# Optimization experiments

Measured on AMD Instinct MI355X. Metric: run time of the kernel, lower is better.

## Reference

```python
import jax, jax.numpy as jnp
from jax import lax
import numpy as np

D_MODEL = 1024
BATCH = 16
SEQ = 4096
DEPTH = 2

N_EVEN = (DEPTH + 1) // 2
N_ODD = DEPTH // 2

HGRN_KDIM = 128
HGRN_WIDTH = D_MODEL // 2
HGRN_HEADS = HGRN_WIDTH // HGRN_KDIM
HGRN_VDIM = HGRN_WIDTH // HGRN_HEADS
HGRN_CHUNK = 64

FOX_HDIM = 64
FOX_WIDTH = D_MODEL // 2
FOX_HEADS = FOX_WIDTH // FOX_HDIM
FOX_BLOCK = 128

MIX_WIDTH = HGRN_WIDTH + FOX_WIDTH
AB_IN = 4 * HGRN_WIDTH + 4 * FOX_WIDTH + FOX_HEADS

RWKV_HDIM = 64
RWKV_HEADS = D_MODEL // RWKV_HDIM
DECAY_LORA = 64
AAA_LORA = 64
GATE_LORA = 128

D_FF = 4 * D_MODEL

RMS_EPS = 1e-6
GN_EPS = 64e-5


def rmsnorm(x, g, eps=RMS_EPS):
    xf = x.astype(jnp.float32)
    y = xf * lax.rsqrt(jnp.mean(xf * xf, axis=-1, keepdims=True) + eps)
    return (y * g.astype(jnp.float32)).astype(x.dtype)


def hgrn2_chunkwise(q, k, v, log_f):
    B, S, H, DK = q.shape
    DV = v.shape[-1]
    C = HGRN_CHUNK
    NC = S // C

    def to_chunks(t):
        return t.astype(jnp.float32).reshape(B, NC, C, H, t.shape[-1]).transpose(1, 0, 3, 2, 4)

    qc, kc, vc, gc = to_chunks(q), to_chunks(k), to_chunks(v), to_chunks(log_f)
    causal = jnp.tril(jnp.ones((C, C), dtype=bool))[:, :, None]

    def step(state, inp):
        qb, kb, vb, gb = inp
        b = jnp.cumsum(gb, axis=2)
        diff = b[:, :, :, None, :] - b[:, :, None, :, :]
        decay = jnp.exp(jnp.where(causal, diff, -jnp.inf))
        scores = jnp.einsum('bhtd,bhtsd,bhsd->bhts', qb, decay, kb)
        o = (jnp.einsum('bhts,bhsv->bhtv', scores, vb)
             + jnp.einsum('bhtd,bhdv->bhtv', qb * jnp.exp(b), state))
        b_last = b[:, :, -1:, :]
        state = (state * jnp.exp(b_last[:, :, 0, :])[..., None]
                 + jnp.einsum('bhsd,bhsv->bhdv', kb * jnp.exp(b_last - b), vb))
        return state, o

    s0 = jnp.zeros((B, H, DK, DV), jnp.float32)
    _, o = lax.scan(step, s0, (qc, kc, vc, gc))
    return o.transpose(1, 0, 3, 2, 4).reshape(B, S, H, DV)


def fox_attention(q, k, v, log_f):
    B, S, H, Dh = q.shape
    scale = Dh ** -0.5
    c = jnp.cumsum(log_f.astype(jnp.float32), axis=1).transpose(0, 2, 1)
    qh = q.transpose(0, 2, 1, 3)
    kh = k.transpose(0, 2, 1, 3)
    vh = v.transpose(0, 2, 1, 3)
    q_idx = jnp.arange(FOX_BLOCK)
    outs = []
    for i in range(S // FOX_BLOCK):
        q0 = i * FOX_BLOCK
        kv_len = q0 + FOX_BLOCK
        qb = qh[:, :, q0:kv_len]
        kb = kh[:, :, :kv_len]
        vb = vh[:, :, :kv_len]
        logits = (jnp.einsum('bhqd,bhkd->bhqk', qb, kb).astype(jnp.float32) * scale
                  + c[:, :, q0:kv_len, None] - c[:, :, None, :kv_len])
        mask = (q0 + q_idx)[:, None] >= jnp.arange(kv_len)[None, :]
        p = jax.nn.softmax(jnp.where(mask, logits, -jnp.inf), axis=-1)
        outs.append(jnp.einsum('bhqk,bhkd->bhqd', p.astype(vb.dtype), vb))
    return jnp.concatenate(outs, axis=2).transpose(0, 2, 1, 3)


def hgrn_fox_mixer(h, w_in, lb, hgrn_norm_g, fox_fb, fox_q_g, fox_k_g, w_out):
    B, S, _ = h.shape
    proj = h @ w_in
    sizes = [HGRN_WIDTH] * 4 + [FOX_WIDTH] * 4
    splits = np.cumsum(sizes).tolist()
    a_q, a_f, a_i, a_g, b_q, b_k, b_v, b_g, b_f = jnp.split(proj, splits, axis=-1)

    lbf = lb.astype(jnp.float32)
    f = lbf + (1.0 - lbf) * jax.nn.sigmoid(a_f.astype(jnp.float32))
    hd = (B, S, HGRN_HEADS, HGRN_KDIM)
    o_a = hgrn2_chunkwise(jax.nn.silu(a_q).reshape(hd), (1.0 - f).reshape(hd),
                          a_i.reshape(B, S, HGRN_HEADS, HGRN_VDIM), jnp.log(f).reshape(hd))
    o_a = rmsnorm(o_a, hgrn_norm_g.reshape(HGRN_HEADS, HGRN_VDIM))
    o_a = o_a * jax.nn.silu(a_g.astype(jnp.float32)).reshape(B, S, HGRN_HEADS, HGRN_VDIM)

    fd = (B, S, FOX_HEADS, FOX_HDIM)
    q = rmsnorm(b_q.reshape(fd), fox_q_g)
    k = rmsnorm(b_k.reshape(fd), fox_k_g)
    log_fg = jax.nn.log_sigmoid((b_f + fox_fb).astype(jnp.float32))
    o_b = fox_attention(q, k, b_v.reshape(fd), log_fg)
    o_b = o_b * jax.nn.sigmoid(b_g).reshape(fd)

    y = jnp.concatenate([o_a.reshape(B, S, HGRN_WIDTH).astype(h.dtype),
                         o_b.reshape(B, S, FOX_WIDTH).astype(h.dtype)], axis=-1)
    return y @ w_out


def wkv7_scan(r, w, k, v, a, b):
    B, S, H, N = r.shape

    def step(state, inp):
        r_t, w_t, k_t, v_t, a_t, b_t = inp
        sa = jnp.einsum('bhvk,bhk->bhv', state, a_t)
        state = (state * w_t[:, :, None, :] + sa[..., None] * b_t[:, :, None, :]
                 + v_t[..., None] * k_t[:, :, None, :])
        return state, jnp.einsum('bhvk,bhk->bhv', state, r_t)

    xs = tuple(t.astype(jnp.float32).transpose(1, 0, 2, 3) for t in (r, w, k, v, a, b))
    s0 = jnp.zeros((B, H, N, N), jnp.float32)
    _, y = lax.scan(step, s0, xs)
    return y.transpose(1, 0, 2, 3)


def rwkv7_mixer(h, mu, w_rkv, w0, w1, w2, a0, a1, a2, g1, g2, k_k, k_a, r_k, lnx_g, lnx_b, w_o):
    B, S, D = h.shape
    H, N = RWKV_HEADS, RWKV_HDIM
    xx = jnp.pad(h, ((0, 0), (1, 0), (0, 0)))[:, :-1] - h
    mixed = h[:, :, None, :] + xx[:, :, None, :] * mu
    xr, xw, xk, xv, xa, xg = [mixed[:, :, i] for i in range(6)]

    r = xr @ w_rkv[0]
    k = xk @ w_rkv[1]
    v = xv @ w_rkv[2]
    w_log = -jax.nn.softplus(-(w0 + jnp.tanh(xw @ w1) @ w2).astype(jnp.float32)) - 0.5
    decay = jnp.exp(-jnp.exp(w_log))
    a = jax.nn.sigmoid((a0 + (xa @ a1) @ a2).astype(jnp.float32))
    g = jax.nn.sigmoid(xg @ g1) @ g2

    hs = (B, S, H, N)
    kk = (k * k_k).astype(jnp.float32).reshape(hs)
    kk = kk * lax.rsqrt(jnp.maximum(jnp.sum(kk * kk, axis=-1, keepdims=True), 1e-24))
    k = k.astype(jnp.float32) * (1.0 + (a - 1.0) * k_a.astype(jnp.float32))
    r4, k4, v4 = r.astype(jnp.float32).reshape(hs), k.reshape(hs), v.astype(jnp.float32).reshape(hs)
    a4 = a.reshape(hs)

    y = wkv7_scan(r4, decay.reshape(hs), k4, v4, -kk, kk * a4)
    mean = jnp.mean(y, axis=-1, keepdims=True)
    var = jnp.mean(jnp.square(y - mean), axis=-1, keepdims=True)
    y = ((y - mean) * lax.rsqrt(var + GN_EPS)).reshape(B, S, D) * lnx_g + lnx_b
    bonus = jnp.sum(r4 * k4 * r_k.astype(jnp.float32), axis=-1, keepdims=True) * v4
    y = y + bonus.reshape(B, S, D)
    return (y * g).astype(h.dtype) @ w_o


def sqrelu_mlp(h, w_up, w_down):
    return jnp.square(jax.nn.relu(h @ w_up)) @ w_down


def setup_inputs(seed: int = 0) -> dict:
    key = jax.random.key(seed)
    ks = iter(jax.random.split(key, 40))
    D = D_MODEL

    def nrm(shape, scale):
        return jax.random.normal(next(ks), shape, jnp.float32) * scale

    def unif(shape, lo, hi):
        return jax.random.uniform(next(ks), shape, jnp.float32, lo, hi)

    return {
        "x": nrm((BATCH, SEQ, D), 1.0),
        "norm_mix_g": 1.0 + nrm((DEPTH, D), 0.02),
        "norm_ffn_g": 1.0 + nrm((DEPTH, D), 0.02),
        "ab_w_in": nrm((N_EVEN, D, AB_IN), D ** -0.5),
        "hgrn_lower_bounds": nrm((DEPTH + 1, HGRN_WIDTH), 0.1),
        "hgrn_norm_g": 1.0 + nrm((N_EVEN, HGRN_WIDTH), 0.02),
        "fox_forget_bias": 2.0 + nrm((N_EVEN, FOX_HEADS), 0.1),
        "fox_q_norm_g": 1.0 + nrm((N_EVEN, FOX_HDIM), 0.02),
        "fox_k_norm_g": 1.0 + nrm((N_EVEN, FOX_HDIM), 0.02),
        "ab_w_out": nrm((N_EVEN, MIX_WIDTH, D), MIX_WIDTH ** -0.5),
        "rwkv_mu": unif((N_ODD, 6, D), 0.0, 1.0),
        "rwkv_w_rkv": nrm((N_ODD, 3, D, D), D ** -0.5),
        "rwkv_w0": nrm((N_ODD, D), 0.5),
        "rwkv_w1": nrm((N_ODD, D, DECAY_LORA), D ** -0.5),
        "rwkv_w2": nrm((N_ODD, DECAY_LORA, D), 0.1 * DECAY_LORA ** -0.5),
        "rwkv_a0": nrm((N_ODD, D), 0.1),
        "rwkv_a1": nrm((N_ODD, D, AAA_LORA), D ** -0.5),
        "rwkv_a2": nrm((N_ODD, AAA_LORA, D), 0.1 * AAA_LORA ** -0.5),
        "rwkv_g1": nrm((N_ODD, D, GATE_LORA), D ** -0.5),
        "rwkv_g2": nrm((N_ODD, GATE_LORA, D), GATE_LORA ** -0.5),
        "rwkv_k_k": 0.85 + nrm((N_ODD, D), 0.02),
        "rwkv_k_a": 1.0 + nrm((N_ODD, D), 0.02),
        "rwkv_r_k": nrm((N_ODD, RWKV_HEADS, RWKV_HDIM), 0.1),
        "rwkv_lnx_g": 1.0 + nrm((N_ODD, D), 0.02),
        "rwkv_lnx_b": nrm((N_ODD, D), 0.02),
        "rwkv_w_o": nrm((N_ODD, D, D), D ** -0.5),
        "mlp_w_up": nrm((DEPTH, D, D_FF), D ** -0.5),
        "mlp_w_down": nrm((DEPTH, D_FF, D), D_FF ** -0.5),
    }


def reference(x, norm_mix_g, norm_ffn_g, ab_w_in, hgrn_lower_bounds, hgrn_norm_g,
              fox_forget_bias, fox_q_norm_g, fox_k_norm_g, ab_w_out, rwkv_mu, rwkv_w_rkv,
              rwkv_w0, rwkv_w1, rwkv_w2, rwkv_a0, rwkv_a1, rwkv_a2, rwkv_g1, rwkv_g2,
              rwkv_k_k, rwkv_k_a, rwkv_r_k, rwkv_lnx_g, rwkv_lnx_b, rwkv_w_o,
              mlp_w_up, mlp_w_down):
    lb_all = jnp.cumsum(jax.nn.softmax(hgrn_lower_bounds.astype(jnp.float32), axis=0), axis=0)
    h = x
    for layer in range(DEPTH):
        j = layer // 2
        hn = rmsnorm(h, norm_mix_g[layer])
        if layer % 2 == 0:
            mix = hgrn_fox_mixer(hn, ab_w_in[j], lb_all[layer], hgrn_norm_g[j],
                                 fox_forget_bias[j], fox_q_norm_g[j], fox_k_norm_g[j],
                                 ab_w_out[j])
        else:
            mix = rwkv7_mixer(hn, rwkv_mu[j], rwkv_w_rkv[j], rwkv_w0[j], rwkv_w1[j],
                              rwkv_w2[j], rwkv_a0[j], rwkv_a1[j], rwkv_a2[j], rwkv_g1[j],
                              rwkv_g2[j], rwkv_k_k[j], rwkv_k_a[j], rwkv_r_k[j],
                              rwkv_lnx_g[j], rwkv_lnx_b[j], rwkv_w_o[j])
        h = h + mix
        h = h + sqrelu_mlp(rmsnorm(h, norm_ffn_g[layer]), mlp_w_up[layer], mlp_w_down[layer])
    return h
```

## Files before the change

kernel.hip:

```cpp
#include <hip/hip_runtime.h>
#include <hip/hip_cooperative_groups.h>
#include <hip/hip_bf16.h>
#include <cstdio>
#include <cstdint>
#include <cmath>
namespace cg = cooperative_groups;

namespace pg8 {
#define PG8_LAS __attribute__((address_space(3)))
typedef unsigned short bf16_t;
typedef short bf16x8 __attribute__((ext_vector_type(8)));
typedef float f32x4 __attribute__((ext_vector_type(4)));
typedef unsigned u32x4 __attribute__((ext_vector_type(4)));
constexpr int BM = 256, BK = 64, HALF = 128, HTB = HALF * BK * 2  , STAGE_BYTES = 8 * HTB, NXCD = 8, WGM = 8;

__host__ __device__ __forceinline__ int lds_byte(int r, int c) { const int st = (r >> 4) * 2 + (c >> 5), rr = r & 15, cc = c & 31, ob = rr * 64 + cc * 2; return st * 1024 + (ob ^ (((ob >> 9) & 1) << 5)); }
__host__ __device__ __forceinline__ void stage_rc(int b, int& R, int& C) { const int st = b / 1024, sb = b % 1024, swz = sb ^ (((sb >> 9) & 1) << 5); R = (st >> 1) * 16 + swz / 64; C = (st & 1) * 32 + (swz % 64) / 2; }
__host__ __device__ __forceinline__ int perm32(int rho) { const int n = rho >> 4, i = rho & 15; return 8 * (i >> 2) + 4 * n + (i & 3); }

struct Unit { int pm, pn; };
struct Gemm { const bf16_t* A; const bf16_t* Bt; int M, N, K, lda, amode; };
__device__ __forceinline__ const char* a_base(const Gemm& g, const Unit& u) {
    if (g.amode == 1) return (const char*)g.A + (size_t)((u.pm >> 4) * 4097 + 1 + (u.pm & 15) * 256) * g.lda * 2;
    if (g.amode == 3) return (const char*)g.A + (size_t)(u.pn >> 2) * ((size_t)65536 * 1024 * 2) + (size_t)u.pm * 256 * g.lda * 2;
// ... 322 lines not shown
    if(GK){DMA_K((t)+3,sl_cur);} if(GV){DMA_V((t)+1,sl_next);} \
    CMASK(C0,C1,t); \
    { float a=MX3(C0[0],C0[1],C1[0]),b=MX3(C0[2],C0[3],C1[1]); a=MX3(a,C1[2],C1[3]); \
      _Pragma("unroll") for(int r=4;r<16;r+=4){a=MX3(a,C0[r],C0[r+1]);b=MX3(b,C0[r+2],C0[r+3]);a=MX3(a,C1[r],C1[r+1]);b=MX3(b,C1[r+2],C1[r+3]);} \
      float rm=__builtin_fmaxf(a,b); { auto rr=__builtin_amdgcn_permlane32_swap(__float_as_uint(rm),__float_as_uint(rm),false,false); rm=__builtin_fmaxf(__uint_as_float(rr[0]),__uint_as_float(rr[1])); } \
      resc=false; \
      if(__builtin_expect(__any(rm>(float)THRL),0)){ const float dl=__builtin_fmaxf(rm,0.f); mhat+=dl; \
        _Pragma("unroll") for(int r=0;r<16;++r){C0[r]-=dl;C1[r]-=dl;} \
        const float f=__builtin_amdgcn_exp2f(-dl); l_reg*=f; if(hi==0)wsf[r32]=f; resc=true; } } \
    SBAR(); \
    GAPB(o[0]=__builtin_amdgcn_mfma_f32_32x32x16_bf16(PAF(0),VFR(0),o[0],0,0,0), C0,0); \
    GAPB(o[1]=__builtin_amdgcn_mfma_f32_32x32x16_bf16(PAF(0),VFR(4),o[1],0,0,0), C0,4); \
    KRD(GL,0); GAPB(o[0]=__builtin_amdgcn_mfma_f32_32x32x16_bf16(PAF(1),VFR(1),o[0],0,0,0), C0,8); \
    KRD(GL,1); GAPB(o[1]=__builtin_amdgcn_mfma_f32_32x32x16_bf16(PAF(1),VFR(5),o[1],0,0,0), C0,12); \
    KRD(GL,2); GAPB(o[0]=__builtin_amdgcn_mfma_f32_32x32x16_bf16(PAF(2),VFR(2),o[0],0,0,0), C1,0); \
    KRD(GL,3); GAPB(o[1]=__builtin_amdgcn_mfma_f32_32x32x16_bf16(PAF(2),VFR(6),o[1],0,0,0), C1,4); \
    GAPB(o[0]=__builtin_amdgcn_mfma_f32_32x32x16_bf16(PAF(3),VFR(3),o[0],0,0,0), C1,8); \
    GAPB(o[1]=__builtin_amdgcn_mfma_f32_32x32x16_bf16(PAF(3),VFR(7),o[1],0,0,0), C1,12); \
    }while(0)
  int t=1;
  #undef CMASK
  #define CMASK(P0,P1,t) do{}while(0)
  for(;t+5<NT;t+=2){
    STEP(pB0,pB1,pA0,pA1,t,true,true,true);     WAIT_BAR(2); RESC(); ROT();
    STEP(pA0,pA1,pB0,pB1,t+1,true,true,true);   WAIT_BAR(2); RESC(); ROT();
  }
  #undef CMASK
  #define CMASK(P0,P1,t) do{int jb_=(t)-(NT-4); if(jb_>=0)cmask(P0,P1,jb_,qrel,hi);}while(0)
  #define ENDW(tt) do{ if((tt)+3<NT){WAIT_BAR(2);} else if((tt)+2<NT){WAIT_BAR(1);} else {WAIT_BAR(0);} }while(0)
  for(;t+1<NT;t+=2){
    STEP(pB0,pB1,pA0,pA1,t,(t+3<NT),(t+1<NT),(t+1<NT));       ENDW(t);   RESC(); ROT();
    STEP(pA0,pA1,pB0,pB1,t+1,(t+4<NT),(t+2<NT),(t+2<NT));     ENDW(t+1); RESC(); ROT();
  }
  STEP(pB0,pB1,pA0,pA1,NT-1,false,false,false); RESC();
  { float sacc=pB0[0]+pB0[1]; _Pragma("unroll") for(int r=2;r<16;++r)sacc+=pB0[r]; _Pragma("unroll") for(int r=0;r<16;++r)sacc+=pB1[r]; l_reg+=sacc;
    pw0=(u32x4){PKW(pB0,0),PKW(pB0,2),PKW(pB0,4),PKW(pB0,6)};pw1=(u32x4){PKW(pB0,8),PKW(pB0,10),PKW(pB0,12),PKW(pB0,14)};pw2=(u32x4){PKW(pB1,0),PKW(pB1,2),PKW(pB1,4),PKW(pB1,6)};pw3=(u32x4){PKW(pB1,8),PKW(pB1,10),PKW(pB1,12),PKW(pB1,14)};
    SBAR(); pv(o,vb0+sl_cur,PAF(0),PAF(1),PAF(2),PAF(3)); }
  #undef PKW
  #undef PAF
  #undef VFR
  #undef PIN
  #undef MX3
  #undef GAPA
  #undef GAPB
  #undef EX
  #undef VRD
  #undef KRD
  #undef STEP
  #undef ENDW
  {auto rr=__builtin_amdgcn_permlane32_swap(__float_as_uint(l_reg),__float_as_uint(l_reg),false,false);l_reg=__uint_as_float(rr[0])+__uint_as_float(rr[1]);}
  if(hi==0)wsf[32+r32]=l_reg;asm volatile("s_waitcnt lgkmcnt(0)":::"memory");
  float rli[16];
  #pragma unroll
  for(int r=0;r<16;++r)rli[r]=__builtin_amdgcn_rcpf(wsf[32+crow(r,hi)]);
  bf16*Ow=O+(rowbase+q0+wid*QBLK)*OPITCH+h*D; const _Float16*Gw=BG+(rowbase+q0+wid*QBLK)*DM+h*D;
  { bf16*stg=(bf16*)(shm+LDS_OST)+wid*2048;
    #pragma unroll
    for(int r=0;r<16;++r){const int orow=crow(r,hi);
      #pragma unroll
      for(int d0=0;d0<2;++d0)stg[orow*64+d0*32+r32]=__float2bfloat16(o[d0][r]*rli[r]);}
    asm volatile("s_waitcnt lgkmcnt(0)":::"memory");
    #pragma unroll
    for(int i=0;i<4;++i){const int row=i*8+(lane>>3),ch=lane&7; const u32x4 v=*(const u32x4*)(stg+row*64+ch*8);
      typedef _Float16 h8_t __attribute__((ext_vector_type(8))); const h8_t gg=*(const h8_t*)(Gw+(long)row*DM+ch*8); u32x4 w;
      #pragma unroll
      for(int j=0;j<4;++j){ const float lo=__uint_as_float(v[j]<<16)*(float)gg[2*j], hi_=__uint_as_float(v[j]&0xffff0000u)*(float)gg[2*j+1]; w[j]=cvtpk_s(lo,hi_); }
      ATTN_STORE16(Ow+(long)row*OPITCH+ch*8,w);} }
  asm volatile("s_waitcnt lgkmcnt(0)\n\ts_barrier":::"memory");
  #undef DMA_K
  #undef DMA_V
  #undef CINIT
  #undef CINIT1
  #undef CMASK
  #undef START
  #undef RESC
  #undef ROT
}
constexpr int ATTN_LDS_BYTES=LDS_BYTES;
struct AttnTensors { const bf16* Q; const bf16* K; const bf16* V; bf16* O; const float* SSK; const float* CBG; const float* GQ; const float* GK; const _Float16* BG; };
struct AttnUnit { int bh; int qb; };
struct StaticOrder {
  int vcu,nmine,base;
  __device__ __forceinline__ explicit StaticOrder(int grid,int block):vcu(block),nmine(block>=128?14:2),base(block>=128?0:1792){}
  __device__ __forceinline__ bool next(int i,AttnUnit&u)const{ if(i>=nmine)return false; const int L=base+i*128+(vcu&127); u.bh=L>>4; u.qb=L&15; return true; }
  __device__ __forceinline__ void a_ready(const AttnUnit&)const{}
  __device__ __forceinline__ void done(const AttnUnit&)const{}
};
template<class Sched,int THRL=8> __device__ __forceinline__ void attn_phase(char*lds,const AttnTensors&T,const Sched&S){
  AttnUnit u;
  for(int i=0;S.next(i,u);++i){ S.a_ready(u); attn_unit<THRL>(u.bh/NHEAD,u.bh%NHEAD,u.qb,T.Q,T.K,T.V,T.O,T.SSK,T.CBG,T.GQ,T.GK,T.BG,lds); S.done(u); }
}
#undef SBAR
#undef WAIT_BAR
}
#define DI __device__ __forceinline__
#define LAS __attribute__((address_space(3)))
typedef unsigned short u16;
typedef float f32x4 __attribute__((ext_vector_type(4)));
typedef unsigned u32x4 __attribute__((ext_vector_type(4)));
typedef unsigned u32x2 __attribute__((ext_vector_type(2)));
typedef float f32x2 __attribute__((ext_vector_type(2)));
typedef _Float16 h8 __attribute__((ext_vector_type(8)));
typedef _Float16 h4 __attribute__((ext_vector_type(4)));
typedef _Float16 h2 __attribute__((ext_vector_type(2)));
constexpr int NB = 16, SQ = 4096, DMODEL = 1024, TT = NB * SQ, DFF = 4096;
constexpr size_t MiB = 1u << 20;
constexpr size_t WS_LB = 0;
constexpr size_t WS_BAR = 65536, BAR_BYTES = 16384;
constexpr size_t WS_WIN = 1 * MiB, WS_WOUT = 9 * MiB, WS_WUP0 = 11 * MiB, WS_WUP1 = 19 * MiB, WS_WD0 = 27 * MiB, WS_WD1 = 35 * MiB,
                 WS_WBIG = 43 * MiB, WS_WLORA = 49 * MiB, WS_W2 = 56 * MiB, WS_WO = 57 * MiB;
constexpr size_t WS_LF = 60 * MiB, WS_CB = 62 * MiB, WS_SSK = 64 * MiB, WS_SS = 68 * MiB;
constexpr size_t WS_XN = 80 * MiB;
constexpr size_t WS_PROJ = 210 * MiB;
constexpr size_t WS_LH = 978 * MiB;
constexpr size_t WS_RKV = 594 * MiB;
constexpr size_t WS_WAG = 210 * MiB;
constexpr size_t WS_OA = 722 * MiB;
constexpr size_t WS_HB = 850 * MiB;
constexpr size_t WS_END = 1010 * MiB;
constexpr size_t PSTR = (size_t)TT * 512;
constexpr size_t RSTR = (size_t)TT * 1024;
constexpr int LDS_TOTAL = 147456;

typedef __bf16 bf16x2_k __attribute__((ext_vector_type(2)));
DI unsigned pk_bf16(float lo, float hi) { typedef float f2_ __attribute__((ext_vector_type(2))); const f2_ v = {lo, hi}; return __builtin_bit_cast(unsigned, __builtin_convertvector(v, bf16x2_k)); }
DI unsigned pk_f16(float lo, float hi) { h2 v = {(_Float16)lo, (_Float16)hi}; return __builtin_bit_cast(unsigned, v); }
DI float sigm(float x) { return __builtin_amdgcn_rcpf(1.0f + __expf(-x)); }
DI float bf2f(unsigned short b) { return __uint_as_float(((unsigned)b) << 16); }
template <int CTRL> DI float dpp_f(float x) { return __builtin_bit_cast(float, __builtin_amdgcn_update_dpp(0, __builtin_bit_cast(int, x), CTRL, 0xF, 0xF, true)); }
DI float red8(float x) { x += dpp_f<0xB1>(x); x += dpp_f<0x4E>(x); x += dpp_f<0x141>(x); return x; }
DI float red16(float x) { x = red8(x); x += dpp_f<0x140>(x); return x; }
DI float wave_sum(float v) {
#pragma unroll
    for (int o = 1; o < 64; o <<= 1) v += __shfl_xor(v, o);
    return v;
}
DI void st8_bf16(u16* p, const f32x4 a, const f32x4 b) { u32x4 w; w.x = pk_bf16(a[0], a[1]); w.y = pk_bf16(a[2], a[3]); w.z = pk_bf16(b[0], b[1]); w.w = pk_bf16(b[2], b[3]); *(u32x4*)p = w; }
DI void st8_bf16_nt(u16* p, const f32x4 a, const f32x4 b) { u32x4 w; w.x = pk_bf16(a[0], a[1]); w.y = pk_bf16(a[2], a[3]); w.z = pk_bf16(b[0], b[1]); w.w = pk_bf16(b[2], b[3]); __builtin_nontemporal_store(w, (u32x4*)p); }
DI void st8_f16(u16* p, const f32x4 a, const f32x4 b) { u32x4 w; w.x = pk_f16(a[0], a[1]); w.y = pk_f16(a[2], a[3]); w.z = pk_f16(b[0], b[1]); w.w = pk_f16(b[2], b[3]); *(u32x4*)p = w; }

struct EpiArgs { u16* o0; u16* o1; const float* p0; const float* p1; float* f0; float* ss; };
template <int MODE> struct Epi {
    static constexpr bool PERM = true, AFTER_DRAIN = false;
    EpiArgs a; const LAS float* rs = nullptr; mutable int ucnt = 0;
    DI void operator()(const f32x4 (&acc)[2][2][4][2], const pg8::Unit& u, int wr, int wc, int fr, int fq) const {
        const int rbase = u.pm * 256 + wr * 64 + fr;
        if constexpr (MODE == 0) {
            const int grp = u.pn >> 1, cg0 = (u.pn & 1) * 256 + wc * 32 + 8 * fq;
            u16* base = a.o0 + (size_t)grp * PSTR;
            if (grp == 5) {
                LAS float* xch = (LAS float*)rs;
                float ps[2][4][2];
#pragma unroll
                for (int ai = 0; ai < 2; ++ai)
#pragma unroll
                    for (int m = 0; m < 4; ++m)
#pragma unroll
                        for (int bj = 0; bj < 2; ++bj) { const f32x4 v0 = acc[ai][bj][m][0], v1 = acc[ai][bj][m][1];
                            float s = (v0[0] * v0[0] + v0[1] * v0[1]) + (v0[2] * v0[2] + v0[3] * v0[3]) + (v1[0] * v1[0] + v1[1] * v1[1]) + (v1[2] * v1[2] + v1[3] * v1[3]);
                            s += __shfl_xor(s, 16); s += __shfl_xor(s, 32); ps[ai][m][bj] = s;
                            if (fq == 0) xch[(ai * 128 + wr * 64 + m * 16 + fr) * 8 + bj * 4 + wc] = s; }
                asm volatile("s_waitcnt lgkmcnt(0)" ::: "memory"); __builtin_amdgcn_s_barrier(); asm volatile("" ::: "memory");
                const f32x4 gk0 = *(const f32x4*)(a.p1 + (wc & 1) * 32 + 8 * fq), gk1 = *(const f32x4*)(a.p1 + (wc & 1) * 32 + 8 * fq + 4);
#pragma unroll
                for (int ai = 0; ai < 2; ++ai)
#pragma unroll
                    for (int m = 0; m < 4; ++m) { const int row = rbase + ai * 128 + m * 16;
#pragma unroll
                        for (int bj = 0; bj < 2; ++bj) { const float tot = ps[ai][m][bj] + xch[(ai * 128 + wr * 64 + m * 16 + fr) * 8 + bj * 4 + (wc ^ 1)];
                            const float rstd = rsqrtf(tot * (1.0f / 64.0f) + 1e-6f);
                            st8_bf16(base + (size_t)row * 512 + cg0 + bj * 128, acc[ai][bj][m][0] * rstd * gk0, acc[ai][bj][m][1] * rstd * gk1); } }
                return;
            }
            f32x4 lb[2][2];
#pragma unroll
            for (int bj = 0; bj < 2; ++bj) { lb[bj][0] = *(const f32x4*)(a.p0 + cg0 + bj * 128); lb[bj][1] = *(const f32x4*)(a.p0 + cg0 + bj * 128 + 4); }
#pragma unroll
            for (int ai = 0; ai < 2; ++ai)
#pragma unroll
                for (int m = 0; m < 4; ++m) {
                    const int row = rbase + ai * 128 + m * 16;
#pragma unroll
                    for (int bj = 0; bj < 2; ++bj) {
                        f32x4 v0 = acc[ai][bj][m][0], v1 = acc[ai][bj][m][1];
                        u16* dst = base + (size_t)row * 512 + cg0 + bj * 128;
                        if (grp == 0 || grp == 3) {
#pragma unroll
                            for (int j = 0; j < 4; ++j) { v0[j] = v0[j] * sigm(v0[j]); v1[j] = v1[j] * sigm(v1[j]); }
                            st8_f16(dst, v0, v1);
                        } else if (grp == 1) {
#pragma unroll
                            for (int j = 0; j < 4; ++j) { v0[j] = lb[bj][0][j] + (1.0f - lb[bj][0][j]) * sigm(v0[j]); v1[j] = lb[bj][1][j] + (1.0f - lb[bj][1][j]) * sigm(v1[j]); }
                            st8_f16(dst, v0, v1);
                        } else if (grp == 2) { st8_f16(dst, v0, v1);
                        } else if (grp == 7) {
#pragma unroll
                            for (int j = 0; j < 4; ++j) { v0[j] = sigm(v0[j]); v1[j] = sigm(v1[j]); }
                            st8_f16(dst, v0, v1);
                        } else {
                            st8_bf16(dst, v0, v1);
                        }
                    }
                }
        } else if constexpr (MODE == 1) {
            const int col = u.pn * 256 + wc * 32 + 8 * fq;
#pragma unroll
            for (int ai = 0; ai < 2; ++ai)
#pragma unroll
                for (int m = 0; m < 4; ++m) {
                    const int row = rbase + ai * 128 + m * 16; float s = 0.f;
#pragma unroll
                    for (int bj = 0; bj < 2; ++bj) {
                        const size_t off = (size_t)row * 1024 + col + bj * 128;
                        f32x4 r0, r1;
                        if (a.p0) { r0 = *(const f32x4*)(a.p0 + off); r1 = *(const f32x4*)(a.p0 + off + 4); }
                        else { const u32x4 w = *(const u32x4*)(a.o1 + off);
                            r0[0] = __uint_as_float(w.x << 16); r0[1] = __uint_as_float(w.x & 0xffff0000u); r0[2] = __uint_as_float(w.y << 16); r0[3] = __uint_as_float(w.y & 0xffff0000u);
                            r1[0] = __uint_as_float(w.z << 16); r1[1] = __uint_as_float(w.z & 0xffff0000u); r1[2] = __uint_as_float(w.w << 16); r1[3] = __uint_as_float(w.w & 0xffff0000u); }
                        const f32x4 v0 = acc[ai][bj][m][0] + r0, v1 = acc[ai][bj][m][1] + r1;
                        if (a.f0) { *(f32x4*)(a.f0 + off) = v0; *(f32x4*)(a.f0 + off + 4) = v1; }
                        if (a.o0) st8_bf16(a.o0 + off, v0, v1);
                        s += (v0[0] * v0[0] + v0[1] * v0[1]) + (v0[2] * v0[2] + v0[3] * v0[3]) + (v1[0] * v1[0] + v1[1] * v1[1]) + (v1[2] * v1[2] + v1[3] * v1[3]);
                    }
                    if (a.ss) { s += __shfl_xor(s, 16); s += __shfl_xor(s, 32); if (fq == 0) a.ss[(size_t)row * 16 + u.pn * 4 + wc] = s; }
                }
        } else if constexpr (MODE == 2) {
            const int col = u.pn * 256 + wc * 32 + 8 * fq;
#pragma unroll
            for (int ai = 0; ai < 2; ++ai)
#pragma unroll
                for (int m = 0; m < 4; ++m) {
                    const int row = rbase + ai * 128 + m * 16;
                    const float rstd = rs[(ucnt & 1) * 256 + ai * 128 + wr * 64 + m * 16 + fr];
#pragma unroll
                    for (int bj = 0; bj < 2; ++bj) {
                        f32x4 v0 = acc[ai][bj][m][0], v1 = acc[ai][bj][m][1];
#pragma unroll
                        for (int j = 0; j < 4; ++j) { float t0 = fmaxf(v0[j], 0.f) * rstd, t1 = fmaxf(v1[j], 0.f) * rstd; v0[j] = t0 * t0; v1[j] = t1 * t1; }
                        st8_bf16(a.o0 + (size_t)row * 4096 + col + bj * 128, v0, v1);
                    }
                }
            ++ucnt;
        } else if constexpr (MODE == 3 || MODE == 5) {
#pragma unroll
            for (int ai = 0; ai < 2; ++ai)
#pragma unroll
                for (int m = 0; m < 4; ++m) {
                    const int row = rbase + ai * 128 + m * 16;
#pragma unroll
                    for (int bj = 0; bj < 2; ++bj) {
                        f32x4 v0 = acc[ai][bj][m][0], v1 = acc[ai][bj][m][1];
                        if (MODE == 3) { st8_f16(a.o0 + (size_t)(u.pn >> 2) * RSTR + (size_t)row * 1024 + (u.pn & 3) * 256 + bj * 128 + wc * 32 + 8 * fq, v0, v1); }
                        else {
                            if (bj == 1) {
#pragma unroll
                                for (int j = 0; j < 4; ++j) { v0[j] = sigm(v0[j]); v1[j] = sigm(v1[j]); }
                            } else if (wc < 2) {
#pragma unroll
                                for (int j = 0; j < 4; ++j) { v0[j] = 1.0f - 2.0f * __builtin_amdgcn_rcpf(__expf(2.0f * v0[j]) + 1.0f); v1[j] = 1.0f - 2.0f * __builtin_amdgcn_rcpf(__expf(2.0f * v1[j]) + 1.0f); }
                            }
                            st8_bf16(a.o1 + (size_t)row * 256 + bj * 128 + wc * 32 + 8 * fq, v0, v1);
                        }
                    }
                }
        } else if constexpr (MODE == 4) {
            const int grp = u.pn >> 2, c0 = (u.pn & 3) * 256 + wc * 32 + 8 * fq;
            const float* bias = grp == 0 ? a.p0 : a.p1;
#pragma unroll
            for (int ai = 0; ai < 2; ++ai)
#pragma unroll
                for (int m = 0; m < 4; ++m) {
                    const int row = rbase + ai * 128 + m * 16;
#pragma unroll
                    for (int bj = 0; bj < 2; ++bj) {
                        f32x4 bv[2][2]; bv[bj][0] = *(const f32x4*)(bias + c0 + bj * 128); bv[bj][1] = *(const f32x4*)(bias + c0 + bj * 128 + 4);
                        f32x4 v0 = acc[ai][bj][m][0], v1 = acc[ai][bj][m][1]; if (grp < 2) { v0 = v0 + bv[bj][0]; v1 = v1 + bv[bj][1]; }
                        asm volatile("" : "+v"(v0), "+v"(v1));
                        if (grp == 0) {
#pragma unroll
                            for (int j = 0; j < 4; ++j) { v0[j] = __expf(-0.60653066f * sigm(v0[j])); v1[j] = __expf(-0.60653066f * sigm(v1[j])); }
                        } else if (grp == 1) {
#pragma unroll
                            for (int j = 0; j < 4; ++j) { v0[j] = sigm(v0[j]); v1[j] = sigm(v1[j]); }
                        }
                        st8_f16(a.o0 + (size_t)grp * RSTR + (size_t)row * 1024 + c0 + bj * 128, v0, v1);
                    }
                }
        }
    }
};
DI void tr_item(const float* __restrict__ W, int ldw, int col0w, int Nn, u16* WT, int ldt, int row_off, int kcol_off, const float* __restrict__ sc, int scmode, LAS float* scr, int item, int lane) {
    const int nblk = Nn / 32, kb = item / nblk, nb = item % nblk, k0 = 64 * kb, n0 = 32 * nb;
#pragma unroll 8
    for (int i = 0; i < 32; ++i) { const int kk = 2 * i + (lane >> 5); float s = 1.0f; if (scmode == 1) s = sc[k0 + kk]; else if (scmode == 2) s = 1.0f - sc[k0 + kk];
        scr[kk * 33 + (lane & 31)] = W[(size_t)(k0 + kk) * ldw + col0w + n0 + (lane & 31)] * s; }
    asm volatile("s_waitcnt lgkmcnt(0)" ::: "memory");
    const int c = lane & 7;
#pragma unroll
    for (int j = 0; j < 4; ++j) { const int n = (lane >> 3) + 8 * j; const LAS float* s = scr + (8 * c) * 33 + n;
        u32x4 o; o.x = pk_bf16(s[0 * 33], s[1 * 33]); o.y = pk_bf16(s[2 * 33], s[3 * 33]); o.z = pk_bf16(s[4 * 33], s[5 * 33]); o.w = pk_bf16(s[6 * 33], s[7 * 33]);
        *(u32x4*)(WT + (size_t)(row_off + n0 + n) * ldt + kcol_off + k0 + 8 * c) = o; }
    asm volatile("s_waitcnt lgkmcnt(0)" ::: "memory");
}

struct Args { const float* in[28]; float* out; unsigned char* ws; };

DI void p0_prologue(const Args& A, LAS unsigned char* lds, int tid, int lane, int wave) {
    unsigned char* ws = A.ws;
// ... 464 lines not shown
    return b;
}
__device__ __forceinline__ void xcd_barrier_complete(unsigned* bar, unsigned x, unsigned& nloc, unsigned& nx) {
    const unsigned G = gridDim.x * gridDim.y * gridDim.z;
    unsigned sum, cnt, mine, sp = 0u;
    for (;;) {
        sum = 0u; cnt = 0u; mine = 0u;
#pragma unroll
        for (unsigned j = 0; j < 16; ++j) { const unsigned c = xb_ld(&bar[XB_XCNT(j)]); sum += c; cnt += (c > 0u) ? 1u : 0u; mine = (j == x) ? c : mine; }
        if (sum == G) break;
        __builtin_amdgcn_s_sleep(1);
        if ((++sp & 255u) == 0u) { if (xb_ld(&bar[XB_TMO])) break; if (sp > XB_SPIN_CAP) { atomicAdd(&bar[XB_TMO], 1u); break; } }
    }
    nloc = mine > 0u ? mine : 1u; nx = cnt > 0u ? cnt : 1u;
}

__device__ __forceinline__ void xcd_barrier(const XcdBarrier& b) {
    asm volatile("s_waitcnt vmcnt(0)" ::: "memory");
    __syncthreads();
    if (threadIdx.x == 0) {
        unsigned* bar = b.bar;
        __builtin_amdgcn_s_waitcnt(0);
        unsigned nloc = b.st[0], nx = b.st[1];
        if (nloc == 0u) { xcd_barrier_complete(bar, b.x, nloc, nx); b.st[0] = nloc; b.st[1] = nx; }
        const unsigned old = xb_add(&bar[XB_XSUB(b.x)], 1u);
        const unsigned gen = old / nloc;
        if (old + 1u == (gen + 1u) * nloc) {
            __builtin_amdgcn_fence(__ATOMIC_RELEASE, "agent");
            asm volatile("s_waitcnt vmcnt(0)" ::: "memory");
            const unsigned og = xb_add(&bar[XB_TOP], 1u);
            const unsigned tg = og / nx;
            if (og + 1u == (tg + 1u) * nx) xb_add(&bar[XB_TOPGEN], 1u);
            else XB_SPIN(xb_ld(&bar[XB_TOPGEN]) == tg, bar);
            __builtin_amdgcn_fence(__ATOMIC_ACQUIRE, "agent");
            xb_add(&bar[XB_XGEN(b.x)], 1u);
            asm volatile("s_waitcnt vmcnt(0)" ::: "memory");
        } else {
            XB_SPIN(xb_ld(&bar[XB_XGEN(b.x)]) == gen, bar);
            __builtin_amdgcn_fence(__ATOMIC_ACQUIRE, "agent");
            asm volatile("s_waitcnt vmcnt(0)" ::: "memory");
        }
    }
    __syncthreads();
}

struct RstdOrder : pg8::StaticOrder {
    const float* SS; LAS float* rs; mutable int k;
    DI void a_ready(const pg8::Unit& u) const {
        const int tid = threadIdx.x;
        if (tid < 256) { const float* p = SS + (size_t)(u.pm * 256 + tid) * 16;
            const f32x4 q0 = *(const f32x4*)p, q1 = *(const f32x4*)(p + 4), q2 = *(const f32x4*)(p + 8), q3 = *(const f32x4*)(p + 12); const f32x4 qs = (q0 + q1) + (q2 + q3);
            rs[(k & 1) * 256 + tid] = rsqrtf(((qs[0] + qs[1]) + (qs[2] + qs[3])) * (1.0f / 1024.0f) + 1e-6f); }
        ++k;
    }
};
DI void run_gemm_up(LAS unsigned char* lds, const pg8::bf16_t* Amat, const pg8::bf16_t* Bt, const float* SS, u16* HID) {
    pg8::Gemm g{Amat, Bt, TT, 4096, 1024, 1024, 0}; RstdOrder S; S.init(TT, 4096, (int)gridDim.x, (int)blockIdx.x); S.SS = SS; S.rs = (LAS float*)(lds + 131072); S.k = 0;
    Epi<2> E{EpiArgs{HID, nullptr, nullptr, nullptr, nullptr, nullptr}}; E.rs = (const LAS float*)(lds + 131072); E.ucnt = 0;
    pg8::gemm_phase<Epi<2>, RstdOrder, true, true>(lds, g, S, E);
}
template <int MODE> DI void run_gemm(LAS unsigned char* lds, const pg8::bf16_t* Amat, const pg8::bf16_t* Bt, int N, int K, int lda, int amode, const EpiArgs& ea, int rev = 0) {
    pg8::Gemm g{Amat, Bt, TT, N, K, lda, amode}; pg8::StaticOrder S; S.init(TT, N, (int)gridDim.x, (int)blockIdx.x); S.rev = rev;
    Epi<MODE> E{ea}; E.rs = (const LAS float*)(lds + 133120);
    pg8::gemm_phase<Epi<MODE>, pg8::StaticOrder, true, true>(lds, g, S, E);
}

__global__ void __launch_bounds__(512, 2) mega_fwd(Args A) {
    extern __shared__ __attribute__((aligned(16))) unsigned char lds_raw[];
    LAS unsigned char* lds = (LAS unsigned char*)lds_raw;
    cg::grid_group grid = cg::this_grid();
    unsigned char* ws = A.ws;
    volatile LAS unsigned* bst = (volatile LAS unsigned*)(lds + LDS_TOTAL - 64);
    if (threadIdx.x < 2) bst[threadIdx.x] = 0u;
    __syncthreads();
    const XcdBarrier xbar = xcd_barrier_post((unsigned*)(ws + WS_BAR), bst);
#define GSYNC() xcd_barrier(xbar)
#define TIDS int tid = threadIdx.x; asm volatile("" : "+v"(tid) :: "memory"); const int lane = tid & 63, wave = __builtin_amdgcn_readfirstlane(tid >> 6); (void)lane; (void)wave;
    typedef pg8::bf16_t bt;
    { TIDS p0_prologue(A, lds, tid, lane, wave); }
    GSYNC();
    if (A.ws == nullptr) grid.sync();
    { TIDS if (blockIdx.x < 128) fox_cumsum(A, lds, (int)blockIdx.x, tid, lane, wave); }
    { EpiArgs ea{(u16*)(ws + WS_PROJ), nullptr, (const float*)(ws + WS_LB), A.in[8], nullptr, (float*)(ws + WS_SSK)};
      run_gemm<0>(lds, (const bt*)(ws + WS_XN), (const bt*)(ws + WS_WIN), 4096, 1024, 1024, 0, ea, 1); }
    GSYNC();
    {
        const attn_body::bf16* PB = (const attn_body::bf16*)(ws + WS_PROJ);
        const attn_body::AttnTensors AT{PB + 4 * PSTR, PB + 5 * PSTR, PB + 6 * PSTR, (attn_body::bf16*)(ws + WS_XN) + 512, (const float*)(ws + WS_SSK), (const float*)(ws + WS_CB), A.in[7], A.in[8], (const _Float16*)(ws + WS_PROJ) + 7 * PSTR};
        const attn_body::StaticOrder S((int)gridDim.x, (int)blockIdx.x);
        if (blockIdx.x < 128) { TIDS hgrn_mfma_phase(A, lds, tid, lane, wave); }
        __syncthreads();
        attn_body::attn_phase<attn_body::StaticOrder>((char*)lds_raw, AT, S);
    }
    GSYNC();
    { EpiArgs ea{(u16*)(ws + WS_HB), nullptr, A.in[0], nullptr, nullptr, (float*)(ws + WS_SS)};
      run_gemm<1>(lds, (const bt*)(ws + WS_XN), (const bt*)(ws + WS_WOUT), 1024, 1024, 1024, 0, ea); }
    GSYNC();
    run_gemm_up(lds, (const bt*)(ws + WS_HB), (const bt*)(ws + WS_WUP0), (const float*)(ws + WS_SS), (u16*)(ws + WS_PROJ));
    GSYNC();
    { EpiArgs ea{(u16*)A.out, (u16*)(ws + WS_HB), nullptr, nullptr, nullptr, nullptr};
      run_gemm<1>(lds, (const bt*)(ws + WS_PROJ), (const bt*)(ws + WS_WD0), 1024, 4096, 4096, 0, ea, 1); }
    GSYNC();
    { TIDS norm1_phase(A, lane, wave); }
    GSYNC();
    { EpiArgs ea{(u16*)(ws + WS_RKV), (u16*)(ws + WS_LH), nullptr, nullptr, nullptr, nullptr};
      run_gemm<3>(lds, (const bt*)(ws + WS_PROJ), (const bt*)(ws + WS_WBIG), 3072, 1024, 1024, 3, ea);
      run_gemm<5>(lds, (const bt*)(ws + WS_XN), (const bt*)(ws + WS_WLORA), 256, 2048, 1024, 1, ea); }
    GSYNC();
    { TIDS wkv_phase(A, lds, tid, lane, wave); }
    GSYNC();
    { EpiArgs ea{(u16*)(ws + WS_HB), (u16*)A.out, nullptr, nullptr, nullptr, (float*)(ws + WS_SS)};
      run_gemm<1>(lds, (const bt*)(ws + WS_XN), (const bt*)(ws + WS_WO), 1024, 1024, 1024, 0, ea); }
    GSYNC();
    run_gemm_up(lds, (const bt*)(ws + WS_HB), (const bt*)(ws + WS_WUP1), (const float*)(ws + WS_SS), (u16*)(ws + WS_PROJ));
    GSYNC();
    { EpiArgs ea{nullptr, (u16*)(ws + WS_HB), nullptr, nullptr, A.out, nullptr};
      run_gemm<1>(lds, (const bt*)(ws + WS_PROJ), (const bt*)(ws + WS_WD1), 1024, 4096, 4096, 0, ea, 1); }
}

extern "C" void kernel_launch(void* const* d_in, const int* in_sizes, int n_in, void* d_out, int out_size, void* d_ws, size_t ws_size, hipStream_t stream) {
    static int ready = 0;
    if (!ready) {
        if (n_in != 28 || ws_size < WS_END) { fprintf(stderr, "kernel_launch: unexpected n_in %d / ws_size %zu\n", n_in, ws_size); ready = -1; return; }
        if (hipFuncSetAttribute((const void*)mega_fwd, hipFuncAttributeMaxDynamicSharedMemorySize, LDS_TOTAL) != hipSuccess) { fprintf(stderr, "kernel_launch: hipFuncSetAttribute failed\n"); ready = -1; return; }
        int per_cu = 0; (void)hipOccupancyMaxActiveBlocksPerMultiprocessor(&per_cu, (const void*)mega_fwd, 512, LDS_TOTAL); (void)hipGetLastError();
        if (per_cu < 1) fprintf(stderr, "kernel_launch: occupancy query says %d blocks/CU\n", per_cu);
        ready = 1;
    }
    if (ready < 0) return;
    if (hipMemsetAsync((char*)d_ws + WS_BAR, 0, BAR_BYTES, stream) != hipSuccess) { fprintf(stderr, "kernel_launch: memset failed\n"); return; }
    Args a{};
    for (int i = 0; i < 28; ++i) a.in[i] = (const float*)d_in[i];
    a.out = (float*)d_out; a.ws = (unsigned char*)d_ws;
    void* args[] = {&a};
    hipError_t e = hipLaunchCooperativeKernel((const void*)mega_fwd, dim3(256), dim3(512), args, LDS_TOTAL, stream);
    if (e != hipSuccess) fprintf(stderr, "cooperative launch failed: %s\n", hipGetErrorString(e));
}
```

Baseline: 5.329 ms.

## Reverse attention unit order, batch residual loads in epilogue, drop gemm flag

The FoX attention static schedule now walks units in reverse index order, so blocks handle the later (more expensive causal) query blocks first and load balance improves. The MODE 1 GEMM epilogue now issues all residual loads for a row group up front before the adds and stores, so memory latency overlaps instead of being paid per element. The input-projection GEMM call also drops its trailing argument, which changes that GEMM's scheduling variant. Hoisting the loads raises register pressure in the epilogue.

```diff
diff --git a/kernel.hip b/kernel.hip
--- a/kernel.hip
+++ b/kernel.hip
@@ -428,7 +428,7 @@
 struct StaticOrder {
   int vcu,nmine,base;
   __device__ __forceinline__ explicit StaticOrder(int grid,int block):vcu(block),nmine(block>=128?14:2),base(block>=128?0:1792){}
-  __device__ __forceinline__ bool next(int i,AttnUnit&u)const{ if(i>=nmine)return false; const int L=base+i*128+(vcu&127); u.bh=L>>4; u.qb=L&15; return true; }
+  __device__ __forceinline__ bool next(int i,AttnUnit&u)const{ if(i>=nmine)return false; const int L=2047-(base+i*128+(vcu&127)); u.bh=L>>4; u.qb=L&15; return true; }
   __device__ __forceinline__ void a_ready(const AttnUnit&)const{}
   __device__ __forceinline__ void done(const AttnUnit&)const{}
 };
@@ -551,25 +551,40 @@
         } else if constexpr (MODE == 1) {
             const int col = u.pn * 256 + wc * 32 + 8 * fq;
 #pragma unroll
-            for (int ai = 0; ai < 2; ++ai)
+            for (int ai = 0; ai < 2; ++ai) {
+                f32x4 r0[4][2], r1[4][2];
+                if (a.p0) {
+#pragma unroll
+                    for (int m = 0; m < 4; ++m)
+#pragma unroll
+                        for (int bj = 0; bj < 2; ++bj) { const size_t off = (size_t)(rbase + ai * 128 + m * 16) * 1024 + col + bj * 128; r0[m][bj] = *(const f32x4*)(a.p0 + off); r1[m][bj] = *(const f32x4*)(a.p0 + off + 4); }
+                } else {
+                    u32x4 w[4][2];
+#pragma unroll
+                    for (int m = 0; m < 4; ++m)
+#pragma unroll
+                        for (int bj = 0; bj < 2; ++bj) w[m][bj] = *(const u32x4*)(a.o1 + (size_t)(rbase + ai * 128 + m * 16) * 1024 + col + bj * 128);
+#pragma unroll
+                    for (int m = 0; m < 4; ++m)
+#pragma unroll
+                        for (int bj = 0; bj < 2; ++bj) { const u32x4 q = w[m][bj];
+                            r0[m][bj] = (f32x4){__uint_as_float(q.x << 16), __uint_as_float(q.x & 0xffff0000u), __uint_as_float(q.y << 16), __uint_as_float(q.y & 0xffff0000u)};
+                            r1[m][bj] = (f32x4){__uint_as_float(q.z << 16), __uint_as_float(q.z & 0xffff0000u), __uint_as_float(q.w << 16), __uint_as_float(q.w & 0xffff0000u)}; }
+                }
 #pragma unroll
                 for (int m = 0; m < 4; ++m) {
                     const int row = rbase + ai * 128 + m * 16; float s = 0.f;
 #pragma unroll
                     for (int bj = 0; bj < 2; ++bj) {
                         const size_t off = (size_t)row * 1024 + col + bj * 128;
-                        f32x4 r0, r1;
-                        if (a.p0) { r0 = *(const f32x4*)(a.p0 + off); r1 = *(const f32x4*)(a.p0 + off + 4); }
-                        else { const u32x4 w = *(const u32x4*)(a.o1 + off);
-                            r0[0] = __uint_as_float(w.x << 16); r0[1] = __uint_as_float(w.x & 0xffff0000u); r0[2] = __uint_as_float(w.y << 16); r0[3] = __uint_as_float(w.y & 0xffff0000u);
-                            r1[0] = __uint_as_float(w.z << 16); r1[1] = __uint_as_float(w.z & 0xffff0000u); r1[2] = __uint_as_float(w.w << 16); r1[3] = __uint_as_float(w.w & 0xffff0000u); }
-                        const f32x4 v0 = acc[ai][bj][m][0] + r0, v1 = acc[ai][bj][m][1] + r1;
+                        const f32x4 v0 = acc[ai][bj][m][0] + r0[m][bj], v1 = acc[ai][bj][m][1] + r1[m][bj];
                         if (a.f0) { *(f32x4*)(a.f0 + off) = v0; *(f32x4*)(a.f0 + off + 4) = v1; }
                         if (a.o0) st8_bf16(a.o0 + off, v0, v1);
                         s += (v0[0] * v0[0] + v0[1] * v0[1]) + (v0[2] * v0[2] + v0[3] * v0[3]) + (v1[0] * v1[0] + v1[1] * v1[1]) + (v1[2] * v1[2] + v1[3] * v1[3]);
                     }
                     if (a.ss) { s += __shfl_xor(s, 16); s += __shfl_xor(s, 32); if (fq == 0) a.ss[(size_t)row * 16 + u.pn * 4 + wc] = s; }
                 }
+            }
         } else if constexpr (MODE == 2) {
             const int col = u.pn * 256 + wc * 32 + 8 * fq;
 #pragma unroll
@@ -1200,7 +1215,7 @@
     if (A.ws == nullptr) grid.sync();
     { TIDS if (blockIdx.x < 128) fox_cumsum(A, lds, (int)blockIdx.x, tid, lane, wave); }
     { EpiArgs ea{(u16*)(ws + WS_PROJ), nullptr, (const float*)(ws + WS_LB), A.in[8], nullptr, (float*)(ws + WS_SSK)};
-      run_gemm<0>(lds, (const bt*)(ws + WS_XN), (const bt*)(ws + WS_WIN), 4096, 1024, 1024, 0, ea, 1); }
+      run_gemm<0>(lds, (const bt*)(ws + WS_XN), (const bt*)(ws + WS_WIN), 4096, 1024, 1024, 0, ea); }
     GSYNC();
     {
         const attn_body::bf16* PB = (const attn_body::bf16*)(ws + WS_PROJ);
```

Result: no change. 5.278 ms (-1.0%).
